# Optimization experiments

Hardware: AMD Instinct MI355X
Metric: run time of the kernel (lower is better)

## Reference

```python
"""Hybrid decoder trunk with parallel head groups (Hymba-style integration).

Each of DEPTH layers:
  h = RMSNorm(x)
  z = h @ W_in   (one combined projection; columns partitioned among head groups)
    group A: sliding-window GQA (window 128) with per-head attention sinks and a
             T5 relative-position bias (32 log buckets, table shared by all layers)
    group B: RetNet retention, multi-scale per-head decay, chunkwise-recurrent form,
             rotary on q/k, per-head RMS norm, swish output gate
    group C: causal multi-scale pooling (trailing means over 2/4/8/16 positions minus
             the token), per-group linear map, per-channel scale
  x = x + concat(A, B, C) @ W_out
  x = x + relu(RMSNorm(x) @ W_up)^2 @ W_down
final RMSNorm.

Inputs: x (BATCH, SEQ, D_MODEL) float32 plus per-layer stacked weights.
Output: (BATCH, SEQ, D_MODEL).
"""
import jax, jax.numpy as jnp
from jax import lax
import numpy as np

D_MODEL = 1024
BATCH = 2
SEQ = 8192
DEPTH = 4

HEAD_DIM = 64
ATT_Q_HEADS = 6
ATT_KV_HEADS = 2
ATT_GROUP = ATT_Q_HEADS // ATT_KV_HEADS
RET_HEADS = 6
POOL_WIDTH = D_MODEL - (ATT_Q_HEADS + RET_HEADS) * HEAD_DIM
POOL_WINDOWS = (2, 4, 8, 16)
POOL_GROUPS = len(POOL_WINDOWS)
POOL_GROUP_WIDTH = POOL_WIDTH // POOL_GROUPS
WINDOW = 128
BLOCK = 128
RET_CHUNK = 128
N_BUCKETS = 32
MAX_DISTANCE = 128
D_FF = 4 * D_MODEL
RMS_EPS = 1e-6
ROPE_BASE = 10000.0
NEG_INF = -1e30

ATT_Q_W = ATT_Q_HEADS * HEAD_DIM
ATT_KV_W = ATT_KV_HEADS * HEAD_DIM
RET_W = RET_HEADS * HEAD_DIM
IN_SIZES = (ATT_Q_W, ATT_KV_W, ATT_KV_W, RET_W, RET_W, RET_W, RET_W, POOL_WIDTH)
IN_WIDTH = sum(IN_SIZES)
SPLIT_POINTS = tuple(int(v) for v in np.cumsum(IN_SIZES)[:-1])
MIX_WIDTH = ATT_Q_W + RET_W + POOL_WIDTH


def rms_norm(x, g):
    xf = x.astype(jnp.float32)
    y = xf * lax.rsqrt(jnp.mean(xf * xf, axis=-1, keepdims=True) + RMS_EPS)
    return (y * g.astype(jnp.float32)).astype(x.dtype)


def t5_bucket(dist):
    """Unidirectional T5 bucket for static non-negative distances (numpy ints)."""
    max_exact = N_BUCKETS // 2
    n = np.maximum(dist, 0)
    large = max_exact + (np.log(np.maximum(n, 1) / max_exact)
                         / np.log(MAX_DISTANCE / max_exact)
                         * (N_BUCKETS - max_exact)).astype(np.int64)
    large = np.minimum(large, N_BUCKETS - 1)
    return np.where(n < max_exact, n, large).astype(np.int32)


def sliding_window_attention(q, k, v, sinks, rel_bias):
    """q (B,S,Hq,d), k/v (B,S,Hkv,d); banded blocks: each 128-query block sees its
    own block and the previous one, masked to the causal 128-wide window."""
    B, S = q.shape[0], q.shape[1]
    N = S // BLOCK
    qb = q.reshape(B, N, BLOCK, ATT_KV_HEADS, ATT_GROUP, HEAD_DIM)
    kb = k.reshape(B, N, BLOCK, ATT_KV_HEADS, HEAD_DIM)
    vb = v.reshape(B, N, BLOCK, ATT_KV_HEADS, HEAD_DIM)

    def with_prev(t):
        prev = jnp.pad(t, ((0, 0), (1, 0), (0, 0), (0, 0), (0, 0)))[:, :-1]
        return jnp.concatenate([prev, t], axis=2)

    kk, vv = with_prev(kb), with_prev(vb)

    i = np.arange(BLOCK)[:, None]
    j = np.arange(2 * BLOCK)[None, :]
    dist = BLOCK + i - j
    band = (dist >= 0) & (dist < WINDOW)
    in_cur = j >= BLOCK
    blk = jnp.arange(N)[:, None, None]
    valid = jnp.asarray(band)[None] & ((blk > 0) | jnp.asarray(in_cur)[None])

    bias = rel_bias.astype(jnp.float32)[t5_bucket(dist)]
    bias = jnp.transpose(bias, (2, 0, 1)).reshape(ATT_KV_HEADS, ATT_GROUP, BLOCK, 2 * BLOCK)

    scores = jnp.einsum('bnihgd,bnjhd->bnhgij', qb, kk).astype(jnp.float32)
    scores = scores * (HEAD_DIM ** -0.5) + bias
    scores = jnp.where(valid[None, :, None, None], scores, NEG_INF)

    sink = sinks.astype(jnp.float32).reshape(ATT_KV_HEADS, ATT_GROUP)[None, None, :, :, None]
    m = jnp.maximum(scores.max(axis=-1), sink)
    p = jnp.exp(scores - m[..., None])
    denom = p.sum(axis=-1) + jnp.exp(sink - m)
    o = jnp.einsum('bnhgij,bnjhd->bnihgd', p, vv.astype(jnp.float32))
    o = o / jnp.transpose(denom, (0, 1, 4, 2, 3))[..., None]
    return o.reshape(B, S, ATT_Q_W).astype(q.dtype)


def rotary(x, pos):
    """RetNet-style interleaved rotation; x (B,S,H,d)."""
    inv = 1.0 / (ROPE_BASE ** jnp.linspace(0.0, 1.0, HEAD_DIM // 2, dtype=jnp.float32))
    ang = pos.astype(jnp.float32)[:, None] * inv[None, :]
    cos = jnp.cos(ang)[None, :, None, :]
    sin = jnp.sin(ang)[None, :, None, :]
    xf = x.astype(jnp.float32).reshape(x.shape[:-1] + (HEAD_DIM // 2, 2))
    x1, x2 = xf[..., 0], xf[..., 1]
    return jnp.stack([x1 * cos - x2 * sin, x1 * sin + x2 * cos], axis=-1).reshape(x.shape)


def retention(q, k, v, g):
    """Chunkwise-recurrent multi-scale retention; q,k,v,g (B,S,H,d)."""
    B, S = q.shape[0], q.shape[1]
    C = RET_CHUNK
    N = S // C
    H, d = RET_HEADS, HEAD_DIM
    pos = jnp.arange(S)
    qf = rotary(q, pos)
    kf = rotary(k, pos) * (d ** -0.5)
    vf = v.astype(jnp.float32)

    lg = jnp.log(1.0 - 2.0 ** (-5.0 - jnp.arange(H, dtype=jnp.float32)))
    idx = jnp.arange(C, dtype=jnp.float32)
    diff = idx[:, None] - idx[None, :]
    dmask = jnp.where(diff >= 0, jnp.exp(lg[:, None, None] * jnp.maximum(diff, 0.0)), 0.0)

    qc = qf.reshape(B, N, C, H, d)
    kc = kf.reshape(B, N, C, H, d)
    vc = vf.reshape(B, N, C, H, d)

    inner = jnp.einsum('bnihd,bnjhd->bnhij', qc, kc) * dmask
    inner = jnp.einsum('bnhij,bnjhe->bnihe', inner, vc)

    zeta = jnp.exp(lg[:, None] * (C - 1.0 - idx)[None, :])
    U = jnp.einsum('bnjhd,bnjhe,hj->nbhde', kc, vc, zeta)
    g_chunk = jnp.exp(lg * C)[None, :, None, None]

    def step(R, u):
        return R * g_chunk + u, R

    _, R_prev = lax.scan(step, jnp.zeros((B, H, d, d), jnp.float32), U)
    xi = jnp.exp(lg[None, :] * (idx[:, None] + 1.0))
    cross = jnp.einsum('bnihd,nbhde->bnihe', qc, R_prev) * xi[None, None, :, :, None]

    o = inner + cross
    o = o * lax.rsqrt(jnp.mean(o * o, axis=-1, keepdims=True) + RMS_EPS)
    o = o.reshape(B, S, H, d)
    out = jax.nn.silu(g.astype(jnp.float32)) * o
    return out.reshape(B, S, RET_W).astype(q.dtype)


def pool_mixer(u, pool_w, pool_scale):
    """Causal multi-scale pooling; u (B,S,POOL_WIDTH)."""
    B, S = u.shape[0], u.shape[1]
    uf = u.astype(jnp.float32)
    csp = jnp.pad(jnp.cumsum(uf, axis=1), ((0, 0), (1, 0), (0, 0)))
    t = jnp.arange(S)
    groups = []
    for gi, w in enumerate(POOL_WINDOWS):
        sl = slice(gi * POOL_GROUP_WIDTH, (gi + 1) * POOL_GROUP_WIDTH)
        lo = jnp.maximum(t + 1 - w, 0)
        win_sum = csp[:, 1:, sl] - csp[:, lo, sl]
        cnt = (t + 1 - lo).astype(jnp.float32)[None, :, None]
        groups.append(win_sum / cnt - uf[..., sl])
    pooled = jnp.stack(groups, axis=2)
    mixed = jnp.einsum('bsgc,gcd->bsgd', pooled, pool_w.astype(jnp.float32))
    mixed = mixed.reshape(B, S, POOL_WIDTH) * pool_scale.astype(jnp.float32)
    return mixed.astype(u.dtype)


def mixer_sublayer(x, norm_g, w_in, sinks, rel_bias, pool_w, pool_scale, w_out):
    B, S = x.shape[0], x.shape[1]
    h = rms_norm(x, norm_g)
    z = h @ w_in
    qa, ka, va, qr, kr, vr, gr, up = jnp.split(z, SPLIT_POINTS, axis=-1)
    ya = sliding_window_attention(
        qa.reshape(B, S, ATT_Q_HEADS, HEAD_DIM),
        ka.reshape(B, S, ATT_KV_HEADS, HEAD_DIM),
        va.reshape(B, S, ATT_KV_HEADS, HEAD_DIM), sinks, rel_bias)
    yr = retention(qr.reshape(B, S, RET_HEADS, HEAD_DIM),
                   kr.reshape(B, S, RET_HEADS, HEAD_DIM),
                   vr.reshape(B, S, RET_HEADS, HEAD_DIM),
                   gr.reshape(B, S, RET_HEADS, HEAD_DIM))
    yp = pool_mixer(up, pool_w, pool_scale)
    y = jnp.concatenate([ya, yr, yp], axis=-1)
    return x + y @ w_out


def mlp_sublayer(x, norm_g, w_up, w_down):
    h = rms_norm(x, norm_g)
    return x + jnp.square(jax.nn.relu(h @ w_up)) @ w_down


def setup_inputs(seed: int = 0) -> dict:
    key = jax.random.key(seed)
    ks = jax.random.split(key, 12)
    f32 = jnp.float32
    nrm = lambda k, s: jax.random.normal(k, s, dtype=f32)
    return {
        "x": nrm(ks[0], (BATCH, SEQ, D_MODEL)),
        "attn_norm_g": 1.0 + 0.1 * nrm(ks[1], (DEPTH, D_MODEL)),
        "w_in": nrm(ks[2], (DEPTH, D_MODEL, IN_WIDTH)) * D_MODEL ** -0.5,
        "attn_sinks": 0.5 * nrm(ks[3], (DEPTH, ATT_Q_HEADS)),
        "rel_bias": 0.5 * nrm(ks[4], (N_BUCKETS, ATT_Q_HEADS)),
        "pool_w": nrm(ks[5], (DEPTH, POOL_GROUPS, POOL_GROUP_WIDTH, POOL_GROUP_WIDTH)) * POOL_GROUP_WIDTH ** -0.5,
        "pool_scale": 1.0 + 0.1 * nrm(ks[6], (DEPTH, POOL_WIDTH)),
        "w_out": nrm(ks[7], (DEPTH, MIX_WIDTH, D_MODEL)) * MIX_WIDTH ** -0.5,
        "mlp_norm_g": 1.0 + 0.1 * nrm(ks[8], (DEPTH, D_MODEL)),
        "w_up": nrm(ks[9], (DEPTH, D_MODEL, D_FF)) * D_MODEL ** -0.5,
        "w_down": nrm(ks[10], (DEPTH, D_FF, D_MODEL)) * D_FF ** -0.5,
        "final_norm_g": 1.0 + 0.1 * nrm(ks[11], (D_MODEL,)),
    }


def reference(x, attn_norm_g, w_in, attn_sinks, rel_bias, pool_w, pool_scale, w_out,
              mlp_norm_g, w_up, w_down, final_norm_g):
    for layer in range(DEPTH):
        x = mixer_sublayer(x, attn_norm_g[layer], w_in[layer], attn_sinks[layer], rel_bias,
                           pool_w[layer], pool_scale[layer], w_out[layer])
        x = mlp_sublayer(x, mlp_norm_g[layer], w_up[layer], w_down[layer])
    return rms_norm(x, final_norm_g)
```

## Files before the change

kernel.hip:

```cpp
#include <hip/hip_runtime.h>
#include <cstdio>
#include <cstdint>
namespace pg8 {
#define PG8_LAS __attribute__((address_space(3)))
typedef unsigned short bf16_t;
typedef short bf16x8 __attribute__((ext_vector_type(8)));
typedef float f32x4 __attribute__((ext_vector_type(4)));
typedef unsigned u32x4 __attribute__((ext_vector_type(4)));
constexpr int BM = 256, BK = 64, HALF = 128, HTB = HALF * BK * 2  , STAGE_BYTES = 8 * HTB, NXCD = 8, WGM = 4;

__host__ __device__ __forceinline__ int lds_byte(int r, int c) { const int st = (r >> 4) * 2 + (c >> 5), rr = r & 15, cc = c & 31, ob = rr * 64 + cc * 2; return st * 1024 + (ob ^ (((ob >> 9) & 1) << 5)); }
__host__ __device__ __forceinline__ void stage_rc(int b, int& R, int& C) { const int st = b / 1024, sb = b % 1024, swz = sb ^ (((sb >> 9) & 1) << 5); R = (st >> 1) * 16 + swz / 64; C = (st & 1) * 32 + (swz % 64) / 2; }
__host__ __device__ __forceinline__ int perm32(int rho) { const int n = rho >> 4, i = rho & 15; return 8 * (i >> 2) + 4 * n + (i & 3); }

struct Unit { int pm, pn; };
struct Gemm { const bf16_t* A; const bf16_t* Bt; int M, N, K; };

struct StaticOrder {
    int nM, nN, nwg, G, c;
    __host__ __device__ void init(int M, int N, int G_, int c_) { nM = M / BM; nN = N / BM; nwg = nM * nN; G = G_; c = c_; }
    __host__ __device__ bool next(int i, Unit& u) const {
        const long L = (long)i * G + c; if (L >= nwg) return false;
        int wgid = (int)L; { const int q = nwg / NXCD, r = nwg % NXCD, xcd = wgid % NXCD, off = wgid / NXCD; wgid = (xcd < r ? xcd * (q + 1) : r * (q + 1) + (xcd - r) * q) + off; }
        const int nig = WGM * nN, gid = wgid / nig, fm = gid * WGM, gsz = (nM - fm) < WGM ? (nM - fm) : WGM;
// ... 123 lines not shown
#undef PG8_RES_COMP
#undef PG8_RES_STORE
    }
};

template <class Epi, class Sched, bool ALIGN_EPI = false, bool SP2 = false>
__device__ __forceinline__ void gemm_phase(PG8_LAS unsigned char* lds, const Gemm g, const Sched& S, const Epi& E) {
    int tid_ = threadIdx.x; asm volatile("" : "+v"(tid_));
    const int tid = tid_, wid = __builtin_amdgcn_readfirstlane(tid >> 6), lane = tid & 63, wr = wid >> 2, wc = wid & 3, fr = lane & 15, fq = lane >> 4;
    const int K = g.K, nt = K / BK;
    unsigned voffA[2], voffB[2];
#pragma unroll
    for (int i = 0; i < 2; ++i) { int R, C; stage_rc(tid * 16 + i * 8192, R, C); const int Rb = Epi::PERM ? ((Epi::ADJ ? ((R >> 5) << 6) : (R & ~31)) + perm32(R & 31)) : R;
        voffA[i] = (unsigned)(R * K + C) * 2u; voffB[i] = (unsigned)(Rb * K + C) * 2u; }
    const size_t kstep = (size_t)(BK * 2);
    const size_t hstep = (size_t)HALF * K * 2;
    const size_t tstep = 2 * hstep;
    const size_t bhstep = Epi::ADJ ? (size_t)32 * K * 2 : hstep;
    const unsigned ldsw = (unsigned)wid * 1024u;
    const int aoff = lds_byte(wr * 64 + fr, fq * 8), boff = lds_byte(wc * 32 + fr, fq * 8);
#define PG8_SA(b, h) (((b) * 2 + (h)) * HTB)
#define PG8_SB(b, h) ((4 + (b) * 2 + (h)) * HTB)
#define PG8_STAGE(bufoff, gbase, voff) do { _Pragma("unroll") for (int _i = 0; _i < 2; ++_i) \
        __builtin_amdgcn_global_load_lds((const unsigned*)((const char*)(gbase) + (voff)[_i]), (PG8_LAS unsigned*)(lds + (bufoff) + ldsw + _i * 8192), 16, 0, 0); } while (0)
#define PG8_LDA(dst, b, h) do { _Pragma("unroll") for (int m = 0; m < 4; ++m) _Pragma("unroll") for (int k = 0; k < 2; ++k) dst[m][k] = *(const PG8_LAS bf16x8*)(lds + PG8_SA(b, h) + aoff + m * 2048 + k * 1024); } while (0)
#define PG8_LDB(dst, b, h) do { _Pragma("unroll") for (int n = 0; n < 2; ++n) _Pragma("unroll") for (int k = 0; k < 2; ++k) dst[n][k] = *(const PG8_LAS bf16x8*)(lds + PG8_SB(b, h) + boff + n * 2048 + k * 1024); } while (0)
#define PG8_MMA(ai, bj, At, Bt) do { __builtin_amdgcn_s_setprio(1); _Pragma("unroll") for (int m = 0; m < 4; ++m) _Pragma("unroll") for (int n = 0; n < 2; ++n) _Pragma("unroll") for (int k = 0; k < 2; ++k) \
        acc[ai][bj][m][n] = __builtin_amdgcn_mfma_f32_16x16x32_bf16(Bt[n][k], At[m][k], acc[ai][bj][m][n], 0, 0, 0); __builtin_amdgcn_s_setprio(0); } while (0)
#define PG8_WAIT_V(n) asm volatile("s_waitcnt vmcnt(" #n ")" ::: "memory")
#define PG8_WAIT_L(n) asm volatile("s_waitcnt lgkmcnt(" #n ")" ::: "memory")
#define PG8_BAR __builtin_amdgcn_s_barrier()
#define PG8_SCHED __builtin_amdgcn_sched_barrier(0)
    Unit cur, nxt; int ui = 0;
    if (!S.next(0, cur)) return;
    f32x4 acc[2][2][4][2];
#pragma unroll
    for (int a = 0; a < 2; ++a)
#pragma unroll
        for (int b = 0; b < 2; ++b)
#pragma unroll
            for (int m = 0; m < 4; ++m)
#pragma unroll
                for (int n = 0; n < 2; ++n) acc[a][b][m][n] = (f32x4){0.f, 0.f, 0.f, 0.f};
    bf16x8 At[4][2], B0[2][2], B1[2][2];
    const char* cA = (const char*)g.A + (size_t)cur.pm * tstep; const char* cB = (const char*)g.Bt + (size_t)cur.pn * tstep;
    S.a_ready(cur);
    if constexpr (SP2) {
        PG8_STAGE(PG8_SB(0, 0), cB, voffB); PG8_STAGE(PG8_SB(0, 1), cB + bhstep, voffB); PG8_STAGE(PG8_SA(0, 0), cA, voffA); PG8_STAGE(PG8_SA(0, 1), cA + hstep, voffA);
        E.after_first_stage(S);
        if (wr == 1) PG8_BAR;
        PG8_WAIT_V(2); PG8_BAR;
        PG8_STAGE(PG8_SB(1, 0), cB + kstep, voffB); PG8_STAGE(PG8_SA(1, 0), cA + kstep, voffA); PG8_STAGE(PG8_SB(1, 1), cB + bhstep + kstep, voffB);
        PG8_WAIT_V(6); PG8_BAR;
    } else {
        PG8_STAGE(PG8_SB(0, 0), cB, voffB); PG8_STAGE(PG8_SA(0, 0), cA, voffA); PG8_STAGE(PG8_SB(0, 1), cB + bhstep, voffB); PG8_STAGE(PG8_SA(0, 1), cA + hstep, voffA);
        if (wr == 1) PG8_BAR;
        PG8_WAIT_V(4); PG8_BAR;
        PG8_STAGE(PG8_SB(1, 0), cB + kstep, voffB); PG8_STAGE(PG8_SA(1, 0), cA + kstep, voffA); PG8_STAGE(PG8_SB(1, 1), cB + bhstep + kstep, voffB);
        PG8_WAIT_V(6); PG8_BAR;
    }
    for (;;) {
        const bool has_next = S.next(ui + 1, nxt);
        const char* nA = has_next ? (const char*)g.A + (size_t)nxt.pm * tstep : cA; const char* nB = has_next ? (const char*)g.Bt + (size_t)nxt.pn * tstep : cB;
        for (int t = 0; t < nt; t += 2) {
            const bool last = (t == nt - 2);
            const char* a1 = cA + (size_t)(t + 1) * kstep;
            const char* a2 = last ? nA : cA + (size_t)(t + 2) * kstep; const char* b2 = last ? nB : cB + (size_t)(t + 2) * kstep;
            const char* a3 = a2 + kstep; const char* b3 = b2 + kstep;
            if (last && has_next) S.a_ready(nxt);
            if constexpr (SP2) {
            PG8_LDB(B0, 0, 0); PG8_LDB(B1, 0, 1); PG8_SCHED; PG8_LDA(At, 0, 0); PG8_STAGE(PG8_SA(1, 1), a1 + hstep, voffA);
            PG8_WAIT_V(8); PG8_WAIT_L(0); PG8_BAR; PG8_MMA(0, 0, At, B0); PG8_MMA(0, 1, At, B1); PG8_BAR; PG8_SCHED;
            PG8_LDA(At, 0, 1); PG8_STAGE(PG8_SB(0, 0), b2, voffB); PG8_STAGE(PG8_SB(0, 1), b2 + bhstep, voffB); PG8_STAGE(PG8_SA(0, 0), a2, voffA);
            PG8_WAIT_V(8); PG8_WAIT_L(0); PG8_BAR; PG8_MMA(1, 0, At, B0); PG8_MMA(1, 1, At, B1); PG8_BAR; PG8_SCHED;
            PG8_LDB(B0, 1, 0); PG8_LDB(B1, 1, 1); PG8_SCHED; PG8_LDA(At, 1, 0); PG8_STAGE(PG8_SA(0, 1), a2 + hstep, voffA);
            PG8_WAIT_V(8); PG8_WAIT_L(0); PG8_BAR; PG8_MMA(0, 0, At, B0); PG8_MMA(0, 1, At, B1); PG8_BAR; PG8_SCHED;
            PG8_LDA(At, 1, 1); PG8_STAGE(PG8_SB(1, 0), b3, voffB); PG8_STAGE(PG8_SB(1, 1), b3 + bhstep, voffB); PG8_STAGE(PG8_SA(1, 0), a3, voffA);
            PG8_WAIT_V(8); PG8_WAIT_L(0); PG8_BAR; PG8_MMA(1, 0, At, B0); PG8_MMA(1, 1, At, B1); PG8_BAR; PG8_SCHED;
            } else {
            PG8_LDB(B0, 0, 0); PG8_SCHED; PG8_LDA(At, 0, 0); PG8_STAGE(PG8_SA(1, 1), a1 + hstep, voffA);
            PG8_WAIT_L(8); PG8_BAR; PG8_WAIT_L(0); PG8_MMA(0, 0, At, B0); PG8_BAR; PG8_SCHED;
            PG8_LDB(B1, 0, 1); PG8_STAGE(PG8_SB(0, 0), b2, voffB);
            PG8_BAR; PG8_WAIT_L(0); PG8_MMA(0, 1, At, B1); PG8_BAR;
            PG8_LDA(At, 0, 1); PG8_STAGE(PG8_SA(0, 0), a2, voffA);
            PG8_BAR; PG8_WAIT_L(0); PG8_MMA(1, 0, At, B0); PG8_BAR; PG8_SCHED;
            PG8_STAGE(PG8_SB(0, 1), b2 + bhstep, voffB);
            PG8_WAIT_V(6); PG8_BAR; PG8_MMA(1, 1, At, B1); PG8_BAR;
            PG8_LDB(B0, 1, 0); PG8_SCHED; PG8_LDA(At, 1, 0); PG8_STAGE(PG8_SA(0, 1), a2 + hstep, voffA);
            PG8_WAIT_L(8); PG8_BAR; PG8_WAIT_L(0); PG8_MMA(0, 0, At, B0); PG8_BAR; PG8_SCHED;
            PG8_LDB(B1, 1, 1); PG8_STAGE(PG8_SB(1, 0), b3, voffB);
            PG8_BAR; PG8_WAIT_L(0); PG8_MMA(0, 1, At, B1); PG8_BAR;
            PG8_LDA(At, 1, 1); PG8_STAGE(PG8_SA(1, 0), a3, voffA);
            PG8_BAR; PG8_WAIT_L(0); PG8_MMA(1, 0, At, B0); PG8_BAR; PG8_SCHED;
            PG8_STAGE(PG8_SB(1, 1), b3 + bhstep, voffB);
            PG8_WAIT_V(6); PG8_BAR; PG8_MMA(1, 1, At, B1); PG8_BAR;
            }
        }
        if constexpr (ALIGN_EPI) { if (wr == 0) PG8_BAR; }
        if constexpr (!Epi::AFTER_DRAIN) {
            E(acc, cur, wr, wc, fr, fq, ui);
            S.done(cur); }
        if (!has_next) break;
#pragma unroll
        for (int a = 0; a < 2; ++a)
#pragma unroll
            for (int b = 0; b < 2; ++b)
#pragma unroll
                for (int m = 0; m < 4; ++m)
#pragma unroll
                    for (int n = 0; n < 2; ++n) acc[a][b][m][n] = (f32x4){0.f, 0.f, 0.f, 0.f};
        cur = nxt; cA = nA; cB = nB; ++ui;
        if constexpr (ALIGN_EPI) { if (wr == 1) PG8_BAR; }
    }
    PG8_WAIT_V(0);
    if constexpr (!ALIGN_EPI) { if (wr == 0) PG8_BAR; }
    PG8_BAR;
    if constexpr (Epi::AFTER_DRAIN) { E.fused(acc, cur, wr, wc, fr, fq, lds, wid, lane); S.done(cur); }

#undef PG8_SA
#undef PG8_SB
#undef PG8_STAGE
#undef PG8_LDA
#undef PG8_LDB
#undef PG8_MMA
#undef PG8_WAIT_V
#undef PG8_WAIT_L
#undef PG8_BAR
#undef PG8_SCHED
}
}

constexpr int NWAVES = 8, NTHR = NWAVES * 64;
constexpr int SEQ = 8192, DM = 1024, MROWS = 2 * SEQ, NIN = 2432, ZP = 2560, FF = 4096, DEPTH = 4;
constexpr int C_QA = 0, C_KA = 384, C_VA = 512, C_QR = 640, C_KR = 1024, C_VR = 1408, C_GR = 1792, C_UP = 2176;
constexpr int Y_A = 0, Y_R = 384, Y_P = 768;
constexpr int NPHASE = 2 + 7 * DEPTH;

constexpr size_t MiB = 1u << 20;
constexpr size_t WS_CTL = 0, CTL_ZERO_BYTES = 64 * 1024;
constexpr size_t WS_SSQ = 1 * MiB;
constexpr size_t WS_W = 2 * MiB;
constexpr size_t W_LAYER = 23 * MiB, W_IN = 0, W_OUT = 5 * MiB, W_UP = 7 * MiB, W_DN = 15 * MiB;
constexpr size_t WS_XB = 94 * MiB;
constexpr size_t WS_H = 126 * MiB;
constexpr size_t WS_Z = 126 * MiB;
constexpr size_t WS_Y = 206 * MiB;
constexpr size_t WS_U = 238 * MiB;
constexpr size_t WS_ROPE = 254 * MiB;
constexpr size_t WS_END = 256 * MiB;
static_assert(WS_W + DEPTH * W_LAYER <= WS_XB && WS_Z + (size_t)MROWS * ZP * 2 <= WS_Y && WS_Y + (size_t)MROWS * DM * 2 <= WS_U && WS_U + 12 * MiB <= WS_H + 128 * MiB && WS_H + 128 * MiB <= WS_ROPE, "d_ws map");
constexpr size_t WS_BIAST = 128 * 1024;
constexpr size_t WS_PWT = 256 * 1024;
constexpr int CW_BAR = 4096;

constexpr int RING_OFF = 0, RING_BYTES = 131072;
constexpr int MIX_BYTES = 143360;
constexpr int LDSCTL_OFF = MIX_BYTES, MISC_OFF = LDSCTL_OFF + 320;
constexpr int LDS_BYTES = 147456;

#define GAS __attribute__((address_space(1)))
#define LAS __attribute__((address_space(3)))
typedef unsigned short bf16;
typedef unsigned v4u __attribute__((ext_vector_type(4)));
typedef unsigned v2u __attribute__((ext_vector_type(2)));
typedef float f32x4 __attribute__((ext_vector_type(4)));
typedef GAS unsigned gu32;
#define LDS_WAIT() asm volatile("s_waitcnt lgkmcnt(0)" ::: "memory")
__device__ __forceinline__ unsigned f2bf(float f) { unsigned u = __builtin_bit_cast(unsigned, f); return (u + 0x7fffu + ((u >> 16) & 1u)) >> 16; }
__device__ __forceinline__ unsigned pk2(float lo, float hi) { return f2bf(lo) | (f2bf(hi) << 16); }
__device__ __forceinline__ float bflo(unsigned w) { return __uint_as_float(w << 16); }
__device__ __forceinline__ float bfhi(unsigned w) { return __uint_as_float(w & 0xffff0000u); }
__device__ __forceinline__ float bf1(const bf16* p) { return __uint_as_float((unsigned)(*p) << 16); }
__device__ __forceinline__ void ld8(const bf16* p, float (&o)[8]) { const v4u w = *(const v4u*)p; o[0] = bflo(w.x); o[1] = bfhi(w.x); o[2] = bflo(w.y); o[3] = bfhi(w.y); o[4] = bflo(w.z); o[5] = bfhi(w.z); o[6] = bflo(w.w); o[7] = bfhi(w.w); }
__device__ __forceinline__ void st8(bf16* p, const float (&o)[8]) { v4u w; w.x = pk2(o[0], o[1]); w.y = pk2(o[2], o[3]); w.z = pk2(o[4], o[5]); w.w = pk2(o[6], o[7]); *(v4u*)p = w; }
__device__ __forceinline__ float wave_sum(float v) {
#pragma unroll
    for (int o = 1; o < 64; o <<= 1) v += __shfl_xor(v, o);
    return v;
}
__device__ __constant__ unsigned char kT5[128] = {0,1,2,3,4,5,6,7,8,9,10,11,12,13,14,15,16,16,16,17,17,18,18,18,19,19,19,20,20,20,20,21,21,21,21,22,22,22,22,22,23,23,23,23,23,23,24,24,24,24,24,24,25,25,25,25,25,25,25,26,26,26,26,26,26,26,26,27,27,27,27,27,27,27,27,27,27,28,28,28,28,28,28,28,28,28,28,29,29,29,29,29,29,29,29,29,29,29,29,30,30,30,30,30,30,30,30,30,30,30,30,30,30,31,31,31,31,31,31,31,31,31,31,31,31,31,31,31};
__device__ __forceinline__ float ret_lg(int h) { return log1pf(-exp2f(-5.0f - (float)h)); }
#define XB_TMO      128
#define XB_XCNT(j)  (256  + 64 * (j))
#define XB_XSUB(j)  (1280 + 64 * (j))
#define XB_XGEN(j)  (2304 + 64 * (j))
#define XB_TOP      3328
#define XB_TOPGEN   3392
#define XCD_BAR_WORDS 3456
#define XB_SPIN_CAP (1u << 18)

__device__ __forceinline__ unsigned xb_ld(unsigned* p)              { return __hip_atomic_load(p, __ATOMIC_RELAXED, __HIP_MEMORY_SCOPE_AGENT); }
__device__ __forceinline__ unsigned xb_add(unsigned* p, unsigned v) { return __hip_atomic_fetch_add(p, v, __ATOMIC_RELAXED, __HIP_MEMORY_SCOPE_AGENT); }
__device__ __forceinline__ unsigned xb_xcc_id() { return (unsigned)__builtin_amdgcn_s_getreg((3 << 11) | 20) & 0xFu; }
#define XB_SPIN(cond, bar) do { unsigned _sp = 0; while (cond) { __builtin_amdgcn_s_sleep(1); \
    if ((++_sp & 255u) == 0u) { if (xb_ld(&(bar)[XB_TMO])) break; if (_sp > XB_SPIN_CAP) { atomicAdd(&(bar)[XB_TMO], 1u); break; } } } } while (0)

struct XcdBarrier {
    unsigned* bar; unsigned x;
    volatile LAS unsigned* st;
};

__device__ __forceinline__ XcdBarrier xcd_barrier_post(unsigned* bar, volatile LAS unsigned* st) {
    XcdBarrier b; b.bar = bar; b.x = xb_xcc_id(); b.st = st;
    if (threadIdx.x == 0) (void)xb_add(&bar[XB_XCNT(b.x)], 1u);
    return b;
}
__device__ __forceinline__ void xcd_barrier_complete(unsigned* bar, unsigned x, unsigned& nloc, unsigned& nx) {
    const unsigned G = gridDim.x * gridDim.y * gridDim.z;
    unsigned sum, cnt, mine, sp = 0u;
    for (;;) {
        sum = 0u; cnt = 0u; mine = 0u;
#pragma unroll
        for (unsigned j = 0; j < 16; ++j) { const unsigned c = xb_ld(&bar[XB_XCNT(j)]); sum += c; cnt += (c > 0u) ? 1u : 0u; mine = (j == x) ? c : mine; }
        if (sum == G) break;
        __builtin_amdgcn_s_sleep(1);
        if ((++sp & 255u) == 0u) { if (xb_ld(&bar[XB_TMO])) break; if (sp > XB_SPIN_CAP) { atomicAdd(&bar[XB_TMO], 1u); break; } }
    }
    nloc = mine > 0u ? mine : 1u; nx = cnt > 0u ? cnt : 1u;
}

__device__ __forceinline__ void xcd_barrier(const XcdBarrier& b) {
    asm volatile("s_waitcnt vmcnt(0)" ::: "memory");
    __syncthreads();
    if (threadIdx.x == 0) {
        unsigned* bar = b.bar;
        __builtin_amdgcn_s_waitcnt(0);
        unsigned nloc = b.st[0], nx = b.st[1];
        if (nloc == 0u) { xcd_barrier_complete(bar, b.x, nloc, nx); b.st[0] = nloc; b.st[1] = nx; }
        const unsigned old = xb_add(&bar[XB_XSUB(b.x)], 1u);
        const unsigned gen = old / nloc;
        if (old + 1u == (gen + 1u) * nloc) {
            __builtin_amdgcn_fence(__ATOMIC_RELEASE, "agent");
            asm volatile("s_waitcnt vmcnt(0)" ::: "memory");
            const unsigned og = xb_add(&bar[XB_TOP], 1u);
            const unsigned tg = og / nx;
            if (og + 1u == (tg + 1u) * nx) xb_add(&bar[XB_TOPGEN], 1u);
            else XB_SPIN(xb_ld(&bar[XB_TOPGEN]) == tg, bar);
            __builtin_amdgcn_fence(__ATOMIC_ACQUIRE, "agent");
            xb_add(&bar[XB_XGEN(b.x)], 1u);
            asm volatile("s_waitcnt vmcnt(0)" ::: "memory");
        } else {
            XB_SPIN(xb_ld(&bar[XB_XGEN(b.x)]) == gen, bar);
            __builtin_amdgcn_fence(__ATOMIC_ACQUIRE, "agent");
            asm volatile("s_waitcnt vmcnt(0)" ::: "memory");
        }
    }
    __syncthreads();
}

struct Args { const float* in[12]; float* out; unsigned char* ws; int ph_lo, ph_hi; };
struct Frame {
    LAS unsigned char* lds;
    int tid, lane, wave, G, bid;
    GAS unsigned char* ws;
};
__device__ __forceinline__ Frame phase_frame(const Frame& F0) { Frame F = F0; int t = threadIdx.x; asm volatile("" : "+v"(t)); F.tid = t; F.lane = t & 63; F.wave = __builtin_amdgcn_readfirstlane(t >> 6);
    unsigned long long w = (unsigned long long)F0.ws; asm volatile("" : "+s"(w)); F.ws = (GAS unsigned char*)w;
    return F; }
#define A_X        (A.in[0])
#define A_ATTN_G   (A.in[1])
#define A_W_IN     (A.in[2])
#define A_SINKS    (A.in[3])
#define A_RELB     (A.in[4])
#define A_POOLW    (A.in[5])
#define A_POOLS    (A.in[6])
#define A_W_OUT    (A.in[7])
#define A_MLP_G    (A.in[8])
#define A_W_UP     (A.in[9])
#define A_W_DOWN   (A.in[10])
#define A_FINAL_G  (A.in[11])
#define P_SSQ ((float*)(GAS float*)(F.ws + WS_SSQ))
#define P_XB ((bf16*)(GAS bf16*)(F.ws + WS_XB))
#define P_Z ((bf16*)(GAS bf16*)(F.ws + WS_Z))
#define P_Y ((bf16*)(GAS bf16*)(F.ws + WS_Y))
#define P_H ((bf16*)(GAS bf16*)(F.ws + WS_H))
#define P_U ((float*)(GAS float*)(F.ws + WS_U))
#define P_ROPE ((float*)(GAS float*)(F.ws + WS_ROPE))
#define P_BIAST ((float*)(GAS float*)(F.ws + WS_BIAST))
#define P_PWT ((bf16*)(GAS bf16*)(F.ws + WS_PWT))
__device__ __forceinline__ bf16* wptr(const Frame& F, int layer, size_t off) { return (bf16*)(GAS bf16*)(F.ws + WS_W + (size_t)layer * W_LAYER + off); }

#ifndef CONV_AHEAD
#define CONV_AHEAD 1
#endif
struct TItem { const float* W; bf16* WT; const float* gk; int K, N, k0, n0, colmode; };
__device__ __forceinline__ TItem p0_item(const Frame& F, const Args& A, int it) {
    constexpr int I_IN = (DM / 64) * (NIN / 32), I_OUT = (DM / 64) * (DM / 32), I_UP = (DM / 64) * (FF / 32), I_DN = (FF / 64) * (DM / 32), I_L = I_IN + I_OUT + I_UP + I_DN;
    const int l = it / I_L; int r = it % I_L; TItem t;
    if (r < I_IN) { t.W = A_W_IN + (size_t)l * DM * NIN; t.WT = wptr(F, l, W_IN); t.gk = A_ATTN_G + l * DM; t.K = DM; t.N = NIN; t.colmode = 1; }
    else if ((r -= I_IN) < I_OUT) { t.W = A_W_OUT + (size_t)l * DM * DM; t.WT = wptr(F, l, W_OUT); t.gk = nullptr; t.K = DM; t.N = DM; t.colmode = 0; }
    else if ((r -= I_OUT) < I_UP) { t.W = A_W_UP + (size_t)l * DM * FF; t.WT = wptr(F, l, W_UP); t.gk = A_MLP_G + l * DM; t.K = DM; t.N = FF; t.colmode = 0; }
    else { r -= I_UP; t.W = A_W_DOWN + (size_t)l * FF * DM; t.WT = wptr(F, l, W_DN); t.gk = nullptr; t.K = FF; t.N = DM; t.colmode = 0; }
    const int nblk = t.N / 32; t.k0 = 64 * (r / nblk); t.n0 = 32 * (r % nblk);
    return t;
}
__device__ __forceinline__ void p0_item_load(const TItem& t, int lane, float (&v)[32], f32x4 (&g)[2]) {
    const float* src = t.W + (size_t)(t.k0 + (lane >> 5)) * t.N + t.n0 + (lane & 31);
#pragma unroll
    for (int i = 0; i < 32; ++i) v[i] = src[(size_t)(2 * i) * t.N];
    if (t.gk) { const f32x4* gp = (const f32x4*)(t.gk + t.k0 + 8 * (lane & 7)); g[0] = gp[0]; g[1] = gp[1]; } else { g[0] = (f32x4){1.f, 1.f, 1.f, 1.f}; g[1] = g[0]; }
}
__device__ __forceinline__ void p0_item_store(const TItem& t, int lane, const float (&v)[32], const f32x4 (&g)[2], LAS float* scr) {
#pragma unroll
    for (int i = 0; i < 32; ++i) scr[(2 * i + (lane >> 5)) * 33 + (lane & 31)] = v[i];
    LDS_WAIT(); asm volatile("" ::: "memory");
    const int c = lane & 7;
// ... 226 lines not shown
#pragma unroll
        for (int i = 0; i < 12; ++i) { const int item = tid_ + NTHR * i, img = item >> 10, key = (item >> 3) & 127, c = item & 7; v4u w = ureg[i];
            if (img & 1) { const float zeta = __expf(ret_lg(3 * sel + (img >> 1)) * (float)(127 - key));
                w.x = cvtpk(bflo(w.x) * zeta, bfhi(w.x) * zeta); w.y = cvtpk(bflo(w.y) * zeta, bfhi(w.y) * zeta); w.z = cvtpk(bflo(w.z) * zeta, bfhi(w.z) * zeta); w.w = cvtpk(bflo(w.w) * zeta, bfhi(w.w) * zeta); }
            *(LAS v4u*)(UI + img * (128 * KP) + key * KP + 8 * c) = w; }
        __syncthreads();
        OPAQUE_TID(4);
        for (int task = F.wave; task < 12; task += 8) {
            const int hh = task >> 2, et = (task >> 1) & 1, dt = task & 1, h = 3 * sel + hh;
            const LAS bf16* kimg = UI + (2 * hh) * (128 * KP); const LAS bf16* vimg = UI + (2 * hh + 1) * (128 * KP);
            f32x16 acc;
#pragma unroll
            for (int r = 0; r < 16; ++r) acc[r] = 0.f;
#pragma unroll
            for (int ks = 0; ks < 8; ++ks) acc = __builtin_amdgcn_mfma_f32_32x32x16_bf16(trfrag_nat(vimg, 16 * ks, 32 * et, lane), trfrag_nat(kimg, 16 * ks, 32 * dt, lane), acc, 0, 0, 0);
            float* o = P_U + ((size_t)(b * 6 + h) * 64 + n) * 4096 + (32 * et) * 64 + 32 * dt + l31;
#pragma unroll
            for (int r = 0; r < 16; ++r) o[crow(r, hi) * 64] = acc[r];
        }
    }
}
#undef OPAQUE_TID

__device__ __forceinline__ void mix_scan_pair(const Frame& F0, const Args& A) {
    const Frame F = phase_frame(F0);
    const int NW_ = 12 * 4096 / 32;
    for (int wi = F.bid * NWAVES + F.wave; wi < NW_; wi += F.G * NWAVES) {
        const int chain = wi * 32 + (F.lane & 31), half = F.lane >> 5, bh = chain >> 12, de = chain & 4095, h = bh % 6;
        const float gch = __expf(ret_lg(h) * 128.0f);
        float* p = P_U + ((size_t)bh * 64 + 32 * half) * 4096 + de;
        float v[32];
#pragma unroll
        for (int k = 0; k < 32; ++k) v[k] = p[(size_t)k * 4096];
        float R = 0.f;
#pragma unroll
        for (int k = 0; k < 32; ++k) { const float u = v[k]; v[k] = R; R = R * gch + u; }
        const float carry = __shfl_xor(R, 32);
        float cf = half ? 1.0f : 0.0f;
#pragma unroll
        for (int k = 0; k < 32; ++k) { p[(size_t)k * 4096] = v[k] + cf * carry; cf *= gch; }
    }
}

constexpr int R3_VS = 384 * KP * 2, R3_RS = 2 * R3_VS, R3_DT = R3_RS + 192 * KP * 2;
static_assert(R3_DT + 3 * 160 * 4 <= MIX_BYTES, "retention-out LDS map");
__device__ __forceinline__ void mix_retout3(const Frame& F0, const Args& A) {
    const Frame F = phase_frame(F0);
    const int lane = F.lane, l31 = lane & 31, hi = lane >> 5;
    LAS bf16* KS = (LAS bf16*)(F.lds + RING_OFF);
    LAS bf16* VS = (LAS bf16*)(F.lds + RING_OFF + R3_VS);
    LAS bf16* RS = (LAS bf16*)(F.lds + RING_OFF + R3_RS);
    LAS float* DT = (LAS float*)(F.lds + RING_OFF + R3_DT);
    const int w = F.wave;
    const int nt = (w < 3 || w == 7) ? 1 : 2;
    const int th0 = w < 3 ? w : (w < 6 ? w - 3 : (w == 6 ? 0 : 2)), tq0 = w < 3 ? 3 : (w < 6 ? 2 : 1);
    const int th1 = w < 6 ? w - 3 : 1, tq1 = w < 6 ? 0 : 1;
    const int vbid = (F.G % 8 == 0) ? (F.bid & 7) * (F.G >> 3) + (F.bid >> 3) : F.bid;
    for (int u = vbid; u < 256; u += F.G) {
        const int hp = u & 1, bn = u >> 1, b = bn >> 6, n = bn & 63, row0 = b * SEQ + n * 128;
        v4u kreg[6], vreg[6]; f32x4 rreg[6]; bf16x8 qf[2][4]; v2u greg[2][8];
#pragma unroll
        for (int i = 0; i < 6; ++i) { const int item = F.tid + NTHR * i, hh = item >> 10, key = (item >> 3) & 127, c = item & 7;
            const bf16* rp = P_Z + (size_t)(row0 + key) * ZP + (3 * hp + hh) * 64 + 8 * c;
            kreg[i] = *(const v4u*)(rp + C_KR); vreg[i] = *(const v4u*)(rp + C_VR); }
#pragma unroll
        for (int i = 0; i < 6; ++i) { const int item = F.tid + NTHR * i, hh = item >> 10, e = (item >> 4) & 63, d4 = item & 15;
            rreg[i] = *(const f32x4*)(P_U + ((size_t)(b * 6 + 3 * hp + hh) * 64 + n) * 4096 + e * 64 + 4 * d4); }
#pragma unroll
        for (int ti = 0; ti < 2; ++ti) { const int th = ti ? th1 : th0, tq = ti ? tq1 : tq0, h = 3 * hp + th, rowq = row0 + 32 * tq + l31;
            if (ti < nt) {
                const bf16* qp = P_Z + (size_t)rowq * ZP + C_QR + h * 64 + 8 * hi;
#pragma unroll
                for (int ks = 0; ks < 4; ++ks) qf[ti][ks] = *(const bf16x8*)(qp + 16 * ks);
                const bf16* gp = P_Z + (size_t)rowq * ZP + C_GR + h * 64 + 4 * hi;
#pragma unroll
                for (int j = 0; j < 8; ++j) greg[ti][j] = *(const v2u*)(gp + 32 * (j >> 2) + 8 * (j & 3));
            } }
        __syncthreads();
#pragma unroll
        for (int i = 0; i < 6; ++i) { const int item = F.tid + NTHR * i, hh = item >> 10, key = (item >> 3) & 127, c = item & 7;
            *(LAS v4u*)(KS + (hh * 128 + key) * KP + 8 * c) = kreg[i]; *(LAS v4u*)(VS + (hh * 128 + key) * KP + 8 * c) = vreg[i]; }
#pragma unroll
        for (int i = 0; i < 6; ++i) { const int item = F.tid + NTHR * i, hh = item >> 10, e = (item >> 4) & 63, d4 = item & 15;
            v2u w2; w2.x = cvtpk(rreg[i][0], rreg[i][1]); w2.y = cvtpk(rreg[i][2], rreg[i][3]); *(LAS v2u*)(RS + (hh * 64 + e) * KP + 4 * d4) = w2; }
        { const float lg0 = ret_lg(3 * hp), lg1 = ret_lg(3 * hp + 1), lg2 = ret_lg(3 * hp + 2);
          for (int e = F.tid; e < 3 * 160; e += NTHR) { const int hh = e / 160, diff = e % 160 - 32; const float lgv = hh == 0 ? lg0 : (hh == 1 ? lg1 : lg2); DT[e] = diff >= 0 ? __expf(lgv * (float)diff) : 0.f; } }
        __syncthreads();
#pragma unroll
        for (int ti = 0; ti < 2; ++ti) {
            if (ti < nt) {
                const int hh = ti ? th1 : th0, qb = ti ? tq1 : tq0, h = 3 * hp + hh, rowq = row0 + 32 * qb + l31; const float lg = ret_lg(h);
                f32x16 O[2], C[2];
#pragma unroll
                for (int r = 0; r < 16; ++r) { O[0][r] = 0.f; O[1][r] = 0.f; C[0][r] = 0.f; C[1][r] = 0.f; }
#pragma unroll
                for (int eh = 0; eh < 2; ++eh)
#pragma unroll
                    for (int ks = 0; ks < 4; ++ks) C[eh] = __builtin_amdgcn_mfma_f32_32x32x16_bf16(rowfrag(RS, hh * 64 + 32 * eh + l31, 16 * ks + 8 * hi), qf[ti][ks], C[eh], 0, 0, 0);
                for (int kt = 0; kt <= qb; ++kt) {
                    f32x16 S;
#pragma unroll
                    for (int r = 0; r < 16; ++r) S[r] = 0.f;
#pragma unroll
                    for (int ks = 0; ks < 4; ++ks) S = __builtin_amdgcn_mfma_f32_32x32x16_bf16(rowfrag(KS, hh * 128 + 32 * kt + l31, 16 * ks + 8 * hi), qf[ti][ks], S, 0, 0, 0);
                    const int dbase = 32 * (qb - kt) + l31 + 32;
#pragma unroll
                    for (int r = 0; r < 16; ++r) S[r] *= DT[hh * 160 + dbase - crow(r, hi)];
#pragma unroll
                    for (int s2 = 0; s2 < 2; ++s2) { const bf16x8 pf = pack8(S, s2);
#pragma unroll
                        for (int eh = 0; eh < 2; ++eh) O[eh] = __builtin_amdgcn_mfma_f32_32x32x16_bf16(trfrag_perm(VS + hh * (128 * KP), 32 * kt + 16 * s2, 32 * eh, lane), pf, O[eh], 0, 0, 0); }
                }
                const float xi = __expf(lg * (float)(32 * qb + l31 + 1));
                float ms = 0.f;
#pragma unroll
                for (int eh = 0; eh < 2; ++eh)
#pragma unroll
                    for (int r = 0; r < 16; ++r) { const float o = O[eh][r] + xi * C[eh][r]; O[eh][r] = o; ms += o * o; }
                ms += __shfl_xor(ms, 32);
                const float rn = __builtin_amdgcn_rsqf(ms * (1.0f / 64.0f) + 1e-6f);
                bf16* yp = P_Y + (size_t)rowq * DM + Y_R + h * 64;
#pragma unroll
                for (int eh = 0; eh < 2; ++eh) { v2u o[4];
#pragma unroll
                    for (int a = 0; a < 4; ++a) { const v2u gw = greg[ti][eh * 4 + a];
                        const float g0 = bflo(gw.x), g1 = bfhi(gw.x), g2 = bflo(gw.y), g3 = bfhi(gw.y);
                        const float o0 = g0 * __builtin_amdgcn_rcpf(1.0f + __expf(-g0)) * O[eh][4 * a] * rn, o1 = g1 * __builtin_amdgcn_rcpf(1.0f + __expf(-g1)) * O[eh][4 * a + 1] * rn;
                        const float o2 = g2 * __builtin_amdgcn_rcpf(1.0f + __expf(-g2)) * O[eh][4 * a + 2] * rn, o3 = g3 * __builtin_amdgcn_rcpf(1.0f + __expf(-g3)) * O[eh][4 * a + 3] * rn;
                        o[a].x = cvtpk(o0, o1); o[a].y = cvtpk(o2, o3); }
                    store_row32(yp + 32 * eh, hi, o[0], o[1], o[2], o[3]); }
            }
        }
    }
}
__device__ __forceinline__ void final_norm(const Frame& F0, const Args& A) {
    const Frame F = phase_frame(F0);
    const int gw = F.bid * NWAVES + F.wave, NGW = F.G * NWAVES;
    for (int m = gw; m < MROWS; m += NGW) {
        const GAS v4u* xr = (const GAS v4u*)(P_XB + (size_t)m * DM) + F.lane; float v[16]; float s = 0.f;
#pragma unroll
        for (int j = 0; j < 2; ++j) { const v4u w = xr[64 * j];
            v[8 * j] = bflo(w.x); v[8 * j + 1] = bfhi(w.x); v[8 * j + 2] = bflo(w.y); v[8 * j + 3] = bfhi(w.y); v[8 * j + 4] = bflo(w.z); v[8 * j + 5] = bfhi(w.z); v[8 * j + 6] = bflo(w.w); v[8 * j + 7] = bfhi(w.w); }
#pragma unroll
        for (int e = 0; e < 16; ++e) s += v[e] * v[e];
        const float rs = 1.0f / sqrtf(wave_sum(s) * (1.0f / DM) + 1e-6f);
        GAS f32x4* o = (GAS f32x4*)(A.out + (size_t)m * DM);
#pragma unroll
        for (int j = 0; j < 2; ++j) { const int c0 = 512 * j + 8 * F.lane; const f32x4 g0 = *(const GAS f32x4*)(A_FINAL_G + c0), g1 = *(const GAS f32x4*)(A_FINAL_G + c0 + 4);
            o[c0 / 4] = (f32x4){v[8 * j] * rs * g0.x, v[8 * j + 1] * rs * g0.y, v[8 * j + 2] * rs * g0.z, v[8 * j + 3] * rs * g0.w};
            o[c0 / 4 + 1] = (f32x4){v[8 * j + 4] * rs * g1.x, v[8 * j + 5] * rs * g1.y, v[8 * j + 6] * rs * g1.z, v[8 * j + 7] * rs * g1.w}; }
    }
}

__global__ void __launch_bounds__(NTHR, 2) mk_fwd(Args args) {
    extern __shared__ __attribute__((aligned(16))) unsigned char lds[];
    const Args& A = args;
    Frame F;
    F.lds = (LAS unsigned char*)lds;
    F.tid = threadIdx.x; F.lane = F.tid & 63; F.wave = __builtin_amdgcn_readfirstlane(F.tid >> 6); F.G = gridDim.x; F.bid = blockIdx.x; F.ws = (GAS unsigned char*)args.ws;
    for (int u = F.tid; u < (LDS_BYTES - LDSCTL_OFF) / 4; u += NTHR) ((LAS unsigned*)(F.lds + LDSCTL_OFF))[u] = 0u;
    __syncthreads();
    const int lo = args.ph_lo, hi = args.ph_hi;
    XcdBarrier bar; bar.bar = (unsigned*)(F.ws + WS_CTL) + CW_BAR; bar.x = 0; bar.st = nullptr;
    if (hi - lo > 1) bar = xcd_barrier_post((unsigned*)(F.ws + WS_CTL) + CW_BAR, (volatile LAS unsigned*)(F.lds + MISC_OFF) + 8);

    if (lo == 0) { p0_prologue(F, A); if (hi > 1) xcd_barrier(bar); }
    for (int ph = (lo == 0 ? 1 : lo); ph < hi; ++ph) {
        if (ph == NPHASE - 1) break;
        if (ph != 0 && ph != NPHASE - 1) {
            const int layer = (ph - 1) / 7, s = (ph - 1) % 7;
            if (s == 0) {
                pg8::Gemm g{P_XB, wptr(F, layer, W_IN), MROWS, ZP, DM}; pg8::PanelOrder S; S.init(MROWS, ZP, F.G, F.bid);
                LAS float* rtab = (LAS float*)(F.lds + RING_BYTES);
                pg8::EpiIn E{P_Z, ZP, rtab, P_ROPE, P_SSQ};
                pg8::gemm_phase<pg8::EpiIn, pg8::PanelOrder, true, true>(F.lds + RING_OFF, g, S, E);
                if (CONV_AHEAD && layer + 1 < DEPTH) {
                    const int nwg = (MROWS / 256) * (ZP / 256), nmax = (nwg + F.G - 1) / F.G; pg8::Unit ul; const bool busy = S.next(nmax - 1, ul);
                    const int nlast = (ZP / 256) - 4 * (nmax - 1);
                    if ((F.G & 3) == 0 && nlast > 0 && nlast < 4) { if (!busy) { __syncthreads(); const Frame Fc = phase_frame(F); const int nid = 4 - nlast;
                            convert_weights(Fc, A, layer + 1, layer + 2, ((S.vc >> 2) * nid + (S.vc & 3) - nlast) * NWAVES + Fc.wave, (F.G >> 2) * nid * NWAVES); } }
                    else { __syncthreads(); const Frame Fc = phase_frame(F); convert_weights(Fc, A, layer + 1, layer + 2, F.bid * NWAVES + Fc.wave, F.G * NWAVES); }
                }
            } else if (s == 1) {
                mix1_fused(F, A, layer);
            } else if (s == 2) {
                mix_scan_pair(F, A);
            } else if (s == 3) {
                mix_retout3(F, A);
            } else if (s == 4 || s == 6) {
                const bool dn = (s == 6);
                pg8::Gemm g{dn ? P_H : P_Y, wptr(F, layer, dn ? W_DN : W_OUT), MROWS, DM, dn ? FF : DM}; pg8::StaticOrder S; S.init(MROWS, DM, F.G, F.bid);
                pg8::EpiRes E{P_XB, P_SSQ};
                pg8::gemm_phase<pg8::EpiRes, pg8::StaticOrder, true, true>(F.lds + RING_OFF, g, S, E);
            } else {
                pg8::Gemm g{P_XB, wptr(F, layer, W_UP), MROWS, FF, DM}; pg8::StaticOrder S; S.init(MROWS, FF, F.G, F.bid);
                LAS float* rtab = (LAS float*)(F.lds + RING_BYTES);
                pg8::EpiUp E{P_H, FF, rtab, P_SSQ};
                pg8::gemm_phase<pg8::EpiUp, pg8::StaticOrder, true, true>(F.lds + RING_OFF, g, S, E);
            }
        }
        if (ph + 1 < hi) xcd_barrier(bar);
    }
    if (hi == NPHASE) final_norm(F, A);
}

#ifndef MK_ONE_LAUNCH
#define MK_ONE_LAUNCH 1
#endif
extern "C" void kernel_launch(void* const* d_in, const int* in_sizes, int n_in, void* d_out, int out_size, void* d_ws, size_t ws_size, hipStream_t stream) {
    static int grid = 0;
    if (grid == 0) {
        if (n_in != 12 || in_sizes[0] != MROWS * DM || out_size != MROWS * DM || ws_size < WS_END) { fprintf(stderr, "kernel_launch: unexpected shapes (n_in %d, in0 %d, out %d, ws %zu); nothing launched\n", n_in, n_in > 0 ? in_sizes[0] : -1, out_size, ws_size); grid = -1; return; }
        int dev = 0, cus = 0, per_cu = 0;
        if (hipGetDevice(&dev) != hipSuccess || hipDeviceGetAttribute(&cus, hipDeviceAttributeMultiprocessorCount, dev) != hipSuccess) { grid = -1; return; }
        if (hipFuncSetAttribute((const void*)mk_fwd, hipFuncAttributeMaxDynamicSharedMemorySize, LDS_BYTES) != hipSuccess) { fprintf(stderr, "kernel_launch: hipFuncSetAttribute failed\n"); grid = -1; return; }
        if (hipOccupancyMaxActiveBlocksPerMultiprocessor(&per_cu, (const void*)mk_fwd, NTHR, LDS_BYTES) != hipSuccess || per_cu < 1) { fprintf(stderr, "kernel_launch: occupancy query says %d blocks per CU\n", per_cu); per_cu = 1; }
        (void)hipGetLastError();
        grid = cus;
    }
    if (grid < 0) return;
    (void)hipMemsetAsync((char*)d_ws + WS_CTL, 0, CTL_ZERO_BYTES, stream);
    Args a{};
    for (int i = 0; i < 12; ++i) a.in[i] = (const float*)d_in[i];
    a.out = (float*)d_out; a.ws = (unsigned char*)d_ws;
#if MK_ONE_LAUNCH
    a.ph_lo = 0; a.ph_hi = NPHASE;
    hipLaunchKernelGGL(mk_fwd, dim3(grid), dim3(NTHR), LDS_BYTES, stream, a);
#else
    for (int ph = 0; ph < NPHASE; ++ph) { a.ph_lo = ph; a.ph_hi = ph + 1; hipLaunchKernelGGL(mk_fwd, dim3(grid), dim3(NTHR), LDS_BYTES, stream, a); }
#endif
}
```

Before: 1.730 ms.

## Replace grid barriers with 4-block group handoffs before row-local GEMM phases

Switches the out-projection, up and down GEMMs from StaticOrder to PanelOrder tile scheduling. At the boundaries after the retention-output and up-projection phases, the full grid barrier becomes a counter-based handoff among groups of four blocks, which own the same row panel. The handoff skips the agent-scope release fence when all four blocks sit on the same XCD. This cuts global synchronisation cost but relies on the PanelOrder row ownership holding exactly, and on the fence reasoning being correct.

```diff
diff --git a/kernel.hip b/kernel.hip
--- a/kernel.hip
+++ b/kernel.hip
@@ -299,6 +299,7 @@
 constexpr size_t WS_BIAST = 128 * 1024;
 constexpr size_t WS_PWT = 256 * 1024;
 constexpr int CW_BAR = 4096;
+constexpr int CW_GRP = 8192, CW_XID = 12288;
 
 constexpr int RING_OFF = 0, RING_BYTES = 131072;
 constexpr int MIX_BYTES = 143360;
@@ -831,6 +832,20 @@
     }
 }
 
+__device__ __forceinline__ void group_handoff(const XcdBarrier& b, unsigned* cnt, unsigned target, bool same_xcd) {
+    asm volatile("s_waitcnt vmcnt(0)" ::: "memory");
+    __syncthreads();
+    if (threadIdx.x == 0) {
+        __builtin_amdgcn_s_waitcnt(0);
+        if (!same_xcd) { __builtin_amdgcn_fence(__ATOMIC_RELEASE, "agent"); asm volatile("s_waitcnt vmcnt(0)" ::: "memory"); }
+        (void)xb_add(cnt, 1u);
+        XB_SPIN(xb_ld(cnt) < target, b.bar);
+        __builtin_amdgcn_fence(__ATOMIC_ACQUIRE, "agent");
+        asm volatile("s_waitcnt vmcnt(0)" ::: "memory");
+    }
+    __syncthreads();
+}
+
 __global__ void __launch_bounds__(NTHR, 2) mk_fwd(Args args) {
     extern __shared__ __attribute__((aligned(16))) unsigned char lds[];
     const Args& A = args;
@@ -843,7 +858,15 @@
     XcdBarrier bar; bar.bar = (unsigned*)(F.ws + WS_CTL) + CW_BAR; bar.x = 0; bar.st = nullptr;
     if (hi - lo > 1) bar = xcd_barrier_post((unsigned*)(F.ws + WS_CTL) + CW_BAR, (volatile LAS unsigned*)(F.lds + MISC_OFF) + 8);
 
+    const int vc = (F.G % 8 == 0) ? (F.bid & 7) * (F.G >> 3) + (F.bid >> 3) : F.bid;
+    const bool grp_ok = lo == 0 && hi == NPHASE && (F.G & 3) == 0 && (64 % (F.G >> 2)) == 0;
+    unsigned* const ctlw = (unsigned*)(F.ws + WS_CTL);
+    if (grp_ok && F.tid == 0) (void)xb_add(ctlw + CW_XID + vc, 1u + bar.x);
     if (lo == 0) { p0_prologue(F, A); if (hi > 1) xcd_barrier(bar); }
+    bool grp_same = false; unsigned grp_n = 0;
+    if (grp_ok) { grp_same = true;
+#pragma unroll
+        for (int j = 0; j < 4; ++j) grp_same = grp_same && (xb_ld(ctlw + CW_XID + (vc & ~3) + j) == 1u + bar.x); }
     for (int ph = (lo == 0 ? 1 : lo); ph < hi; ++ph) {
         if (ph == NPHASE - 1) break;
         if (ph != 0 && ph != NPHASE - 1) {
@@ -868,17 +891,21 @@
                 mix_retout3(F, A);
             } else if (s == 4 || s == 6) {
                 const bool dn = (s == 6);
-                pg8::Gemm g{dn ? P_H : P_Y, wptr(F, layer, dn ? W_DN : W_OUT), MROWS, DM, dn ? FF : DM}; pg8::StaticOrder S; S.init(MROWS, DM, F.G, F.bid);
+                pg8::Gemm g{dn ? P_H : P_Y, wptr(F, layer, dn ? W_DN : W_OUT), MROWS, DM, dn ? FF : DM}; pg8::PanelOrder S; S.init(MROWS, DM, F.G, F.bid);
                 pg8::EpiRes E{P_XB, P_SSQ};
-                pg8::gemm_phase<pg8::EpiRes, pg8::StaticOrder, true, true>(F.lds + RING_OFF, g, S, E);
+                pg8::gemm_phase<pg8::EpiRes, pg8::PanelOrder, true, true>(F.lds + RING_OFF, g, S, E);
             } else {
-                pg8::Gemm g{P_XB, wptr(F, layer, W_UP), MROWS, FF, DM}; pg8::StaticOrder S; S.init(MROWS, FF, F.G, F.bid);
+                pg8::Gemm g{P_XB, wptr(F, layer, W_UP), MROWS, FF, DM}; pg8::PanelOrder S; S.init(MROWS, FF, F.G, F.bid);
                 LAS float* rtab = (LAS float*)(F.lds + RING_BYTES);
                 pg8::EpiUp E{P_H, FF, rtab, P_SSQ};
-                pg8::gemm_phase<pg8::EpiUp, pg8::StaticOrder, true, true>(F.lds + RING_OFF, g, S, E);
+                pg8::gemm_phase<pg8::EpiUp, pg8::PanelOrder, true, true>(F.lds + RING_OFF, g, S, E);
             }
         }
-        if (ph + 1 < hi) xcd_barrier(bar);
+        if (ph + 1 < hi) {
+            const int s = (ph - 1) % 7;
+            if (grp_ok && (s == 3 || s == 5)) { ++grp_n; group_handoff(bar, ctlw + CW_GRP + 32 * (vc >> 2), 4u * grp_n, grp_same); }
+            else xcd_barrier(bar);
+        }
     }
     if (hi == NPHASE) final_norm(F, A);
 }
```

After: 1.712 ms. No clear change (-1.0%).
